# Performance work log

Hardware: AMD Instinct MI355X
Metric: run time of the kernel (lower is better)

Reference implementation:

```python
import jax, jax.numpy as jnp
from jax import lax
import numpy as np

D_MODEL = 1024
BATCH = 16
SEQ = 2048
DEPTH = 4

CTX_LEN = 256
GRID_W = 64
EPS = 1e-6
ROPE_BASE = 10000.0
Q_BLOCK = 128

MLA_HEADS = 8
MLA_Q_RANK = 384
MLA_KV_RANK = 256
MLA_NOPE = 64
MLA_ROPE = 32
MLA_V = 64
MLA_SCALE = (MLA_NOPE + MLA_ROPE) ** -0.5

GLA_HEADS = 4
GLA_DK = 64
GLA_DV = 128
GLA_GATE_RANK = 16
GLA_GATE_TAU = 16.0
GLA_CHUNK = 64
GLA_QK_W = GLA_HEADS * GLA_DK
GLA_V_W = GLA_HEADS * GLA_DV

NA_HEADS = 8
NA_HEAD_DIM = 64
NA_KH = 8
NA_KW = 16
NA_W = NA_HEADS * NA_HEAD_DIM
NA_SCALE = NA_HEAD_DIM ** -0.5

FFN_HIDDEN = ((8 * D_MODEL + 3 * 256 - 1) // (3 * 256)) * 256

N_BRANCH = 3
MLA_OUT_W = MLA_HEADS * MLA_V
A_SPLITS = (MLA_Q_RANK, MLA_KV_RANK, MLA_ROPE)
B_SPLITS = (GLA_QK_W, GLA_QK_W, GLA_V_W, GLA_V_W, GLA_GATE_RANK, GLA_GATE_RANK)
C_SPLITS = (NA_W, NA_W, NA_W)
GROUP_SPLITS = (sum(A_SPLITS), sum(B_SPLITS), sum(C_SPLITS), N_BRANCH * D_MODEL)
IN_WIDTH = sum(GROUP_SPLITS)


def split_cols(z, sizes):
    idx = np.cumsum(sizes)[:-1].tolist()
    return jnp.split(z, idx, axis=-1)


def rms_norm(x, w):
    xf = x.astype(jnp.float32)
    y = xf * lax.rsqrt(jnp.mean(xf * xf, axis=-1, keepdims=True) + EPS)
    return (y * w.astype(jnp.float32)).astype(x.dtype)


def modulate(h, shift, scale):
    return h * (1 + scale) + shift


def to_heads(t, n_heads):
    b, l, w = t.shape
    return t.reshape(b, l, n_heads, w // n_heads).transpose(0, 2, 1, 3)


def from_heads(t):
    b, h, l, d = t.shape
    return t.transpose(0, 2, 1, 3).reshape(b, l, h * d)


def axial_rope_tables(length):
    t = jnp.arange(length)
    rows = (t // GRID_W).astype(jnp.float32)
    cols = (t % GRID_W).astype(jnp.float32)
    n_freq = MLA_ROPE // 4
    inv_freq = ROPE_BASE ** (-jnp.arange(n_freq, dtype=jnp.float32) / n_freq)
    ang = jnp.concatenate([rows[:, None] * inv_freq, cols[:, None] * inv_freq], axis=-1)
    return jnp.cos(ang), jnp.sin(ang)


def apply_rope(x, cos, sin):
    half = x.shape[-1] // 2
    x1, x2 = x[..., :half], x[..., half:]
    cos = cos.astype(x.dtype)
    sin = sin.astype(x.dtype)
    return jnp.concatenate([x1 * cos - x2 * sin, x1 * sin + x2 * cos], axis=-1)


def dense_attend(q, k, v):
    s = jnp.einsum('bhqd,bhkd->bhqk', q, k).astype(jnp.float32)
    p = jax.nn.softmax(s, axis=-1).astype(v.dtype)
    return jnp.einsum('bhqk,bhkd->bhqd', p, v)


def mla_queries(a, q_norm_w, w_q_up):
    q_down = a[..., :MLA_Q_RANK]
    q = to_heads(rms_norm(q_down, q_norm_w) @ w_q_up, MLA_HEADS)
    return q[..., :MLA_NOPE], q[..., MLA_NOPE:]


def mla_keys(a, kv_norm_w, w_kv_up):
    _, kv_down, k_rope = split_cols(a, A_SPLITS)
    kv = to_heads(rms_norm(kv_down, kv_norm_w) @ w_kv_up, MLA_HEADS)
    return kv[..., :MLA_NOPE], k_rope, kv[..., MLA_NOPE:]


def mla_attend(q_nope, q_rope, k_nope, k_rope, v):
    s = (jnp.einsum('bhqd,bhkd->bhqk', q_nope, k_nope)
         + jnp.einsum('bhqr,bkr->bhqk', q_rope, k_rope)).astype(jnp.float32) * MLA_SCALE
    p = jax.nn.softmax(s, axis=-1).astype(v.dtype)
    return jnp.einsum('bhqk,bhkd->bhqd', p, v)


def mla_mixer(a_lat, a_ctx, q_norm_w, kv_norm_w, w_q_up, w_kv_up, cos, sin, need_ctx_out):
    qn, qr = mla_queries(a_lat, q_norm_w, w_q_up)
    qr = apply_rope(qr, cos, sin)
    kn, kr, v = mla_keys(a_lat, kv_norm_w, w_kv_up)
    kr = apply_rope(kr, cos, sin)
    kn_c, kr_c, v_c = mla_keys(a_ctx, kv_norm_w, w_kv_up)
    kn_all = jnp.concatenate([kn, kn_c], axis=2)
    kr_all = jnp.concatenate([kr, kr_c], axis=1)
    v_all = jnp.concatenate([v, v_c], axis=2)
    b, h, l, _ = qn.shape
    nb = l // Q_BLOCK

    def blocks(t):
        return t.reshape(b, h, nb, Q_BLOCK, t.shape[-1]).transpose(2, 0, 1, 3, 4)

    o = lax.map(lambda qb: mla_attend(qb[0], qb[1], kn_all, kr_all, v_all), (blocks(qn), blocks(qr)))
    o = o.transpose(1, 2, 0, 3, 4).reshape(b, h, l, MLA_V)
    y_lat = from_heads(o)
    y_ctx = None
    if need_ctx_out:
        qn_c, qr_c = mla_queries(a_ctx, q_norm_w, w_q_up)
        y_ctx = from_heads(mla_attend(qn_c, qr_c, kn_c, kr_c, v_c))
    return y_lat, y_ctx


def gla_chunked(q, k, v, log_a, s0):
    b, h, l, _ = q.shape
    dv = v.shape[-1]
    n = l // GLA_CHUNK

    def ch(t):
        return t.reshape(b, h, n, GLA_CHUNK, t.shape[-1])

    q, k, v, log_a = ch(q), ch(k), ch(v), ch(log_a)
    cum = jnp.cumsum(log_a, axis=3)
    last = cum[:, :, :, -1:, :]
    q_dec = q * jnp.exp(cum)
    k_inv = k * jnp.exp(-cum)
    k_end = k * jnp.exp(last - cum)
    lower = jnp.tril(jnp.ones((GLA_CHUNK, GLA_CHUNK), dtype=bool))
    att = jnp.where(lower, jnp.einsum('bhncd,bhnsd->bhncs', q_dec, k_inv), 0.0)
    o_intra = jnp.einsum('bhncs,bhnse->bhnce', att, v)
    kv_chunk = jnp.einsum('bhncd,bhnce->bhnde', k_end, v)
    decay = jnp.exp(last[:, :, :, 0, :])

    def step(state, inp):
        dec, kv = inp
        return dec[..., None] * state + kv, state

    s_final, s_prev = lax.scan(step, s0, (jnp.moveaxis(decay, 2, 0), jnp.moveaxis(kv_chunk, 2, 0)))
    s_prev = jnp.moveaxis(s_prev, 0, 2)
    o_inter = jnp.einsum('bhncd,bhnde->bhnce', q_dec, s_prev)
    return (o_intra + o_inter).reshape(b, h, l, dv), s_final


def gla_bidir(q, k, v, la_f, la_b, s0_f, s0_b):
    o_f, s_f = gla_chunked(q, k, v, la_f, s0_f)
    flip = lambda t: jnp.flip(t, axis=2)
    o_b, s_b = gla_chunked(flip(q), flip(k), flip(v), flip(la_b), s0_b)
    return o_f + flip(o_b), s_f, s_b


def gla_log_decay(lr, w_up, b_up):
    z = (lr @ w_up + b_up).astype(jnp.float32)
    return to_heads(jax.nn.log_sigmoid(z) / GLA_GATE_TAU, GLA_HEADS)


def gla_mixer(b_lat, b_ctx, w_gate_f, b_gate_f, w_gate_b, b_gate_b, norm_w, need_ctx_out):
    def prep(t):
        q, k, v, g, lr_f, lr_b = split_cols(t, B_SPLITS)
        q = to_heads(q, GLA_HEADS).astype(jnp.float32) * (GLA_DK ** -0.5)
        k = to_heads(k, GLA_HEADS).astype(jnp.float32)
        v = to_heads(v, GLA_HEADS).astype(jnp.float32)
        return q, k, v, g, gla_log_decay(lr_f, w_gate_f, b_gate_f), gla_log_decay(lr_b, w_gate_b, b_gate_b)

    def finish(o, g):
        o = rms_norm(o.transpose(0, 2, 1, 3), norm_w)
        b, l = o.shape[0], o.shape[1]
        return o.reshape(b, l, GLA_V_W).astype(g.dtype) * jax.nn.silu(g)

    q_c, k_c, v_c, g_c, laf_c, lab_c = prep(b_ctx)
    s0 = jnp.zeros((q_c.shape[0], GLA_HEADS, GLA_DK, GLA_DV), jnp.float32)
    o_c, s_f, s_b = gla_bidir(q_c, k_c, v_c, laf_c, lab_c, s0, s0)
    q, k, v, g, laf, lab = prep(b_lat)
    o_l, _, _ = gla_bidir(q, k, v, laf, lab, s_f, s_b)
    y_ctx = finish(o_c, g_c) if need_ctx_out else None
    return finish(o_l, g), y_ctx


def na_mixer(c_lat, c_ctx, rpb, need_ctx_out):
    q, k, v = [to_heads(t, NA_HEADS) for t in split_cols(c_lat, C_SPLITS)]
    q_c, k_c, v_c = [to_heads(t, NA_HEADS) for t in split_cols(c_ctx, C_SPLITS)]
    b, h, l, d = q.shape
    rows = l // GRID_W
    kh = min(NA_KH, rows)
    grid = lambda t: t.reshape(b, h, rows, GRID_W, d)
    qg, kg, vg = grid(q * NA_SCALE), grid(k), grid(v)
    col = jnp.arange(GRID_W)
    col_start = jnp.clip(col - NA_KW // 2, 0, GRID_W - NA_KW)
    col_mask = (col[None, :] >= col_start[:, None]) & (col[None, :] < col_start[:, None] + NA_KW)
    col_off = jnp.clip(col[None, :] - col[:, None] + NA_KW - 1, 0, 2 * NA_KW - 2)
    band = kh * GRID_W

    def row_attend(r):
        r0 = jnp.clip(r - kh // 2, 0, rows - kh)
        kb = lax.dynamic_slice_in_dim(kg, r0, kh, axis=2)
        vb = lax.dynamic_slice_in_dim(vg, r0, kh, axis=2)
        qr = lax.dynamic_index_in_dim(qg, r, axis=2, keepdims=False)
        row_off = r0 + jnp.arange(kh) - r + NA_KH - 1
        bias = rpb[:, row_off[:, None, None], col_off[None, :, :]].transpose(0, 2, 1, 3)
        s_band = jnp.einsum('bhqd,bhrkd->bhqrk', qr, kb).astype(jnp.float32) + bias.astype(jnp.float32)
        s_band = jnp.where(col_mask[:, None, :], s_band, -jnp.inf)
        s_ctx = jnp.einsum('bhqd,bhkd->bhqk', qr, k_c).astype(jnp.float32)
        s = jnp.concatenate([s_band.reshape(b, h, GRID_W, band), s_ctx], axis=-1)
        p = jax.nn.softmax(s, axis=-1).astype(v.dtype)
        p_band = p[..., :band].reshape(b, h, GRID_W, kh, GRID_W)
        return (jnp.einsum('bhqrk,bhrkd->bhqd', p_band, vb)
                + jnp.einsum('bhqk,bhkd->bhqd', p[..., band:], v_c))

    o = lax.map(row_attend, jnp.arange(rows))
    y_lat = o.transpose(1, 0, 3, 2, 4).reshape(b, l, h * d)
    y_ctx = from_heads(dense_attend(q_c * NA_SCALE, k_c, v_c)) if need_ctx_out else None
    return y_lat, y_ctx


def merge_branches(ya, yb, yc, gates, w_a_o, w_b_o, w_c_o, w_out):
    ga, gb, gc = jnp.split(jax.nn.sigmoid(gates), N_BRANCH, axis=-1)
    return (ga * (ya @ w_a_o) + gb * (yb @ w_b_o) + gc * (yc @ w_c_o)) @ w_out


def swiglu(u, w_ffn_in, w_ffn_out):
    gate, up = jnp.split(u @ w_ffn_in, 2, axis=-1)
    return (jax.nn.silu(gate) * up) @ w_ffn_out


def hybrid_layer(h, hc, mod, modc, norm1_w, w_in, mla_q_norm_w, mla_kv_norm_w, mla_w_q_up, mla_w_kv_up,
                 gla_w_gate_f, gla_b_gate_f, gla_w_gate_b, gla_b_gate_b, gla_norm_w, na_rpb,
                 w_a_o, w_b_o, w_c_o, w_out, norm2_w, w_ffn_in, w_ffn_out, cos, sin, need_ctx_out):
    sh1, sc1, g1, sh2, sc2, g2 = mod
    csh1, csc1, cg1, csh2, csc2, cg2 = modc
    z = modulate(rms_norm(h, norm1_w), sh1, sc1) @ w_in
    zc = modulate(rms_norm(hc, norm1_w), csh1, csc1) @ w_in
    a, bb, cc, gates = split_cols(z, GROUP_SPLITS)
    a_c, bb_c, cc_c, gates_c = split_cols(zc, GROUP_SPLITS)
# ... rest of the reference not shown
```

## Files before the change

kernel.hip:

```cpp
#include <hip/hip_runtime.h>
#include <hip/hip_cooperative_groups.h>
#include <stdint.h>
#include <cstdio>
namespace cg = cooperative_groups;

typedef unsigned short bf16_t;
typedef short bf16x8 __attribute__((ext_vector_type(8)));
typedef float f32x4 __attribute__((ext_vector_type(4)));
typedef unsigned u32x4 __attribute__((ext_vector_type(4)));
typedef unsigned u32x2 __attribute__((ext_vector_type(2)));
#define DEVI __device__ __forceinline__

constexpr int D = 1024, SEQ = 2048, CTXL = 256, DEPTH = 4, NBATCH = 16;
constexpr int HB = 8;
constexpr int ML = HB * SEQ;
constexpr int MC = HB * CTXL;
constexpr int MH = ML + MC;
constexpr int INW = 6848, FFH = 2816;
constexpr int KVP = SEQ + CTXL;
constexpr int ZQD = 0, ZKVD = 384, ZKR = 640, ZGQ = 672, ZGK = 928, ZGG = 1184, ZLRF = 1696, ZLRB = 1712, ZNQ = 1728, ZNK = 2240, ZW = 2752;
constexpr int ZN = 3840;
constexpr float EPS = 1e-6f;
constexpr float LOG2E = 1.4426950408889634f;

struct P {
  const float *x, *c, *ctx, *c_ctx, *w_mod, *b_mod, *norm1_w, *w_in, *qn_w, *kvn_w, *wq_up, *wkv_up, *wgf, *bgf, *wgb, *bgb, *gla_nw, *rpb,
      *w_a_o, *w_b_o, *w_c_o, *w_out, *norm2_w, *w_ffn_in, *w_ffn_out, *final_w;
  float* out;
  bf16_t *WinA, *WinG, *Wq, *Wkv, *Wa, *Wb, *Wc, *Wout, *Wfi, *Wfo;
  float *mod, *ropec, *ropes, *hc;
  bf16_t *u, *z, *Qm, *Km, *Vtm, *Vtn, *Vtg;
  bf16_t* Sg;
  float* dec;
  bf16_t *ya, *yb, *yc, *mbuf, *act;
  unsigned* bar;
};

DEVI unsigned cvt_pk(float lo, float hi) { unsigned r; asm volatile("v_cvt_pk_bf16_f32 %0, %1, %2" : "=v"(r) : "v"(lo), "v"(hi)); return r; }
DEVI int otid8() { int t = threadIdx.x; asm volatile("" : "+v"(t)); return t; }
DEVI int otid() { return otid8() & 255; }
DEVI int osub() { return __builtin_amdgcn_readfirstlane(otid8() >> 8); }
DEVI int vbid() { return blockIdx.x * 2 + osub(); }
DEVI int vnb() { return gridDim.x * 2; }
DEVI float bf2f(bf16_t h) { return __uint_as_float(((unsigned)h) << 16); }
DEVI float bflo(unsigned w) { return __uint_as_float(w << 16); }
DEVI float bfhi(unsigned w) { return __uint_as_float(w & 0xffff0000u); }
DEVI bf16_t f2bf(float f) { return (bf16_t)(cvt_pk(f, 0.f) & 0xffffu); }
DEVI uint2 pack4(f32x4 v) { uint2 r; r.x = cvt_pk(v[0], v[1]); r.y = cvt_pk(v[2], v[3]); return r; }
DEVI float sigmoidf_(float x) { return __builtin_amdgcn_rcpf(1.f + __expf(-x)); }
DEVI f32x4 mfma16(bf16x8 a, bf16x8 b, f32x4 c) { return __builtin_amdgcn_mfma_f32_16x16x32_bf16(a, b, c, 0, 0, 0); }
DEVI float sumsq8(uint4 v) {
  float s = 0.f, t;
  t = bflo(v.x); s += t * t; t = bfhi(v.x); s += t * t; t = bflo(v.y); s += t * t; t = bfhi(v.y); s += t * t;
  t = bflo(v.z); s += t * t; t = bfhi(v.z); s += t * t; t = bflo(v.w); s += t * t; t = bfhi(v.w); s += t * t;
  return s;
}
DEVI float xrow16_max(float x) {
  auto s_ = __builtin_amdgcn_permlane16_swap(__float_as_uint(x), __float_as_uint(x), false, false);
  x = fmaxf(__uint_as_float(s_[0]), __uint_as_float(s_[1]));
  auto t_ = __builtin_amdgcn_permlane32_swap(__float_as_uint(x), __float_as_uint(x), false, false);
  return fmaxf(__uint_as_float(t_[0]), __uint_as_float(t_[1]));
}
DEVI void row_bp(int r, int& bl, int& pos) {
  if (r < ML) { bl = r >> 11; pos = r & 2047; } else { int rc = r - ML; bl = rc >> 8; pos = SEQ + (rc & 255); }
}


#define XB_TMO      128
#define XB_XCNT(j)  (256  + 64 * (j))
#define XB_XSUB(j)  (1280 + 64 * (j))
#define XB_XGEN(j)  (2304 + 64 * (j))
#define XB_TOP      3328
#define XB_TOPGEN   3392
#define XCD_BAR_WORDS 3456
#define XB_SPIN_CAP (1u << 22)
#define LAS __attribute__((address_space(3)))
DEVI unsigned xb_ld(unsigned* p) { return __hip_atomic_load(p, __ATOMIC_RELAXED, __HIP_MEMORY_SCOPE_AGENT); }
DEVI unsigned xb_add(unsigned* p, unsigned v) { return __hip_atomic_fetch_add(p, v, __ATOMIC_RELAXED, __HIP_MEMORY_SCOPE_AGENT); }
DEVI unsigned xb_xcc_id() { return (unsigned)__builtin_amdgcn_s_getreg((3 << 11) | 20) & 0xFu; }
#define XB_SPIN(cond, bar) do { unsigned _sp = 0; while (cond) { __builtin_amdgcn_s_sleep(1); \
    if ((++_sp & 255u) == 0u) { if (xb_ld(&(bar)[XB_TMO])) break; if (_sp > XB_SPIN_CAP) { atomicAdd(&(bar)[XB_TMO], 1u); break; } } } } while (0)
struct XcdBarrier { unsigned* bar; unsigned x; volatile LAS unsigned* st; };
DEVI XcdBarrier xcd_barrier_post(unsigned* bar, volatile LAS unsigned* st) {
// ... 69 lines not shown
    const int ko_ = (kt_) * 32;                                                                                                       \
    _Pragma("unroll") for (int i = 0; i < AF; ++i)                                                                                    \
        __builtin_amdgcn_global_load_lds((const unsigned*)(ag + (size_t)(64 * i) * lda + ko_), (LAS unsigned*)(sb_ + i * 4096), 16, 0, 0); \
    if (AH && lowhalf)                                                                                                                \
      __builtin_amdgcn_global_load_lds((const unsigned*)(ag + (size_t)(64 * AF) * lda + ko_), (LAS unsigned*)(sb_ + AF * 4096), 16, 0, 0); \
    _Pragma("unroll") for (int i = 0; i < 2; ++i)                                                                                     \
        __builtin_amdgcn_global_load_lds((const unsigned*)(bg + (size_t)(64 * i) * ldb + ko_), (LAS unsigned*)(sb_ + BM * 64 + i * 4096), 16, 0, 0); \
  }
  const int nk = K >> 5;
  DMA_ISSUE(0, 0)
  if (nk > 1) DMA_ISSUE(1, 1)
  int st = 0, st2 = 2;
  for (int kt = 0; kt < nk; ++kt) {
    if (kt + 1 < nk) { if (AH && lowhalf) waitv<AF + 3>(); else waitv<AF + 2>(); }
    else waitv<0>();
    __builtin_amdgcn_s_barrier();
    if (kt + 2 < nk) DMA_ISSUE(st2, kt + 2)
    const unsigned char* Ac = smem + st * STAGE + (wm * MI * 16) * 64 + rofs;
    const unsigned char* Bc = smem + st * STAGE + BM * 64 + (wn * 64) * 64 + rofs;
    bf16x8 bfr[4];
#pragma unroll
    for (int ni = 0; ni < 4; ++ni) bfr[ni] = *(const bf16x8*)(Bc + ni * 1024);
    bf16x8 af[MI];
#pragma unroll
    for (int mi = 0; mi < MI; ++mi) af[mi] = *(const bf16x8*)(Ac + mi * 1024);
#pragma unroll
    for (int mi = 0; mi < MI; ++mi) {
#pragma unroll
      for (int ni = 0; ni < 4; ++ni) acc[mi][ni] = mfma16(bfr[ni], af[mi], acc[mi][ni]);
    }
    __builtin_amdgcn_sched_group_barrier(0x100, 6, 0);
#pragma unroll
    for (int mi = 0; mi < MI; ++mi) {
      __builtin_amdgcn_sched_group_barrier(0x008, 4, 0);
      if (mi + 2 < MI) __builtin_amdgcn_sched_group_barrier(0x100, 1, 0);
    }
    st = (st == 2) ? 0 : st + 1;
    st2 = (st2 == 2) ? 0 : st2 + 1;
  }
  __syncthreads();
}


template <int MI>
DEVI void gemm_dma8(const bf16_t* __restrict__ A, int lda, const bf16_t* __restrict__ Bt, int ldb, int K, f32x4 (&acc)[MI][4], unsigned char* smem) {
  constexpr int BM = MI * 32;
  static_assert(MI == 8 || MI == 9, "gemm_dma8: MI is 8 or 9");
  constexpr bool ODD = (MI == 9);
  constexpr int STAGE = (BM + 256) * 64;
  const int tid = otid8(), lane = tid & 63, wave = __builtin_amdgcn_readfirstlane(tid >> 6), wm = wave >> 2, wn = wave & 3;
  const int lr = tid >> 2, lc = (tid & 3) ^ ((-((lr >> 2) & 3)) & 3);
  const int fr = lane & 15, fq = lane >> 4;
  const int rofs = fr * 64 + ((fq ^ ((-((fr >> 2) & 3)) & 3)) * 16);
  const unsigned voa = (unsigned)(lr * lda + lc * 8) * 2u, vob = (unsigned)(lr * ldb + lc * 8) * 2u;
  __amdgpu_buffer_rsrc_t ra, rb;
  {
    const unsigned long long pa = (unsigned long long)A, pb = (unsigned long long)Bt;
    const unsigned long long ua = ((unsigned long long)__builtin_amdgcn_readfirstlane((unsigned)(pa >> 32)) << 32) | (unsigned)__builtin_amdgcn_readfirstlane((unsigned)pa);
    const unsigned long long ub = ((unsigned long long)__builtin_amdgcn_readfirstlane((unsigned)(pb >> 32)) << 32) | (unsigned)__builtin_amdgcn_readfirstlane((unsigned)pb);
    ra = __builtin_amdgcn_make_buffer_rsrc((void*)ua, (short)0, 0x7ffffff0, 0x00020000);
    rb = __builtin_amdgcn_make_buffer_rsrc((void*)ub, (short)0, 0x7ffffff0, 0x00020000);
  }
  const int slda = __builtin_amdgcn_readfirstlane(lda) * 256, sldb = __builtin_amdgcn_readfirstlane(ldb) * 256;
  unsigned char* ldst = smem + wave * 1024;
  const bool extra = ODD && (wave < 2);
#pragma unroll
  for (int mi = 0; mi < MI; ++mi)
#pragma unroll
    for (int ni = 0; ni < 4; ++ni) acc[mi][ni] = (f32x4){0.f, 0.f, 0.f, 0.f};
  asm volatile("s_waitcnt vmcnt(0)" ::: "memory");
  __syncthreads();
#define DMA8_ISSUE(stage_, kt_)                                                                                                       \
  {                                                                                                                                   \
    unsigned char* sb_ = ldst + (stage_) * STAGE;                                                                                     \
    const int ko_ = (kt_) * 32;                                                                                                       \
    _Pragma("unroll") for (int i = 0; i < 2; ++i)                                                                                     \
        __builtin_amdgcn_raw_ptr_buffer_load_lds(ra, (LAS void*)(sb_ + i * 8192), 16, voa, i * slda + ko_ * 2, 0, 0);                 \
    if (extra)                                                                                                                        \
      __builtin_amdgcn_raw_ptr_buffer_load_lds(ra, (LAS void*)(sb_ + 16384), 16, voa, 2 * slda + ko_ * 2, 0, 0);                      \
    _Pragma("unroll") for (int i = 0; i < 2; ++i)                                                                                     \
        __builtin_amdgcn_raw_ptr_buffer_load_lds(rb, (LAS void*)(sb_ + BM * 64 + i * 8192), 16, vob, i * sldb + ko_ * 2, 0, 0);       \
  }
#define WAIT_NEXT(kt_)                                                                  \
  {                                                                                     \
    if ((kt_) + 3 < nk) { if (extra) waitv<10>(); else waitv<8>(); }                    \
    else if ((kt_) + 2 < nk) { if (extra) waitv<5>(); else waitv<4>(); }                \
    else waitv<0>();                                                                    \
  }
  const int nk = K >> 5;
  DMA8_ISSUE(0, 0)
  DMA8_ISSUE(1, 1)
  DMA8_ISSUE(2, 2)
  if (extra) waitv<10>(); else waitv<8>();
  __builtin_amdgcn_s_barrier();
  if (wm == 1) __builtin_amdgcn_s_barrier();
  __builtin_amdgcn_sched_barrier(0);
  for (int kt = 0; kt < nk; ++kt) {
    const int st = kt & 3;
    if (kt + 3 < nk) DMA8_ISSUE((kt + 3) & 3, kt + 3)
    const unsigned char* Ac = smem + st * STAGE + (wm * MI * 16) * 64 + rofs;
    const unsigned char* Bc = smem + st * STAGE + BM * 64 + (wn * 64) * 64 + rofs;
    bf16x8 bfr[4], af[MI];
#pragma unroll
    for (int ni = 0; ni < 4; ++ni) bfr[ni] = *(const bf16x8*)(Bc + ni * 1024);
#pragma unroll
    for (int mi = 0; mi < MI; ++mi) af[mi] = *(const bf16x8*)(Ac + mi * 1024);
    if (wm == 1) {
      WAIT_NEXT(kt)
      asm volatile("s_waitcnt lgkmcnt(0)" ::: "memory");
    }
    __builtin_amdgcn_sched_barrier(0);
    __builtin_amdgcn_s_barrier();
    __builtin_amdgcn_sched_barrier(0);
#pragma unroll
    for (int mi = 0; mi < MI; ++mi) {
#pragma unroll
      for (int ni = 0; ni < 4; ++ni) acc[mi][ni] = mfma16(bfr[ni], af[mi], acc[mi][ni]);
    }
    if (wm == 0) WAIT_NEXT(kt)
    __builtin_amdgcn_sched_barrier(0);
    __builtin_amdgcn_s_barrier();
    __builtin_amdgcn_sched_barrier(0);
  }
  if (wm == 0) __builtin_amdgcn_s_barrier();
  __syncthreads();
}
#define FOR_ACC8(MI_, ACC_, ...)                                                                 \
  {                                                                                              \
    const int t__ = otid8(), l__ = t__ & 63, w__ = t__ >> 6, wm__ = w__ >> 2, wn__ = w__ & 3;    \
    _Pragma("unroll") for (int mi = 0; mi < MI_; ++mi) {                                         \
      _Pragma("unroll") for (int ni = 0; ni < 4; ++ni) {                                         \
        const int m = wm__ * MI_ * 16 + mi * 16 + (l__ & 15), n = wn__ * 64 + ni * 16 + (l__ >> 4) * 4; \
        f32x4 v = ACC_[mi][ni];                                                                  \
        __VA_ARGS__                                                                              \
// ... 81 lines not shown
  const int tid = otid();
  float* cact = (float*)smem;
  float* red = (float*)(smem + 40960);
  for (int it = vbid(); it < 4 * 96; it += vnb()) {
    const int l = it / 96, n0 = (it % 96) * 64;
    const int col = tid & 63, kg = tid >> 6;
    float acc[17];
#pragma unroll
    for (int b = 0; b < 17; ++b) acc[b] = 0.f;
    for (int pass = 0; pass < 2; ++pass) {
      __syncthreads();
      for (int e = tid; e < 512 * 17; e += 256) {
        const int kk = e & 511, b = e >> 9;
        const float v = (b < 16) ? p.c[b * D + pass * 512 + kk] : p.c_ctx[pass * 512 + kk];
        cact[kk * 20 + b] = v / (1.f + __expf(-v));
      }
      __syncthreads();
      const float* wp = p.w_mod + ((size_t)l * D + pass * 512 + kg * 128) * 6144 + n0 + col;
#pragma unroll 16
      for (int k = 0; k < 128; ++k) {
        const float w = wp[(size_t)k * 6144];
        const float* cp = cact + (kg * 128 + k) * 20;
#pragma unroll
        for (int b = 0; b < 17; ++b) acc[b] += cp[b] * w;
      }
    }
#pragma unroll
    for (int b = 0; b < 17; ++b) red[(kg * 17 + b) * 64 + col] = acc[b];
    __syncthreads();
    for (int e = tid; e < 17 * 64; e += 256) {
      const int b = e >> 6, cc = e & 63;
      const float v = red[(0 * 17 + b) * 64 + cc] + red[(1 * 17 + b) * 64 + cc] + red[(2 * 17 + b) * 64 + cc] + red[(3 * 17 + b) * 64 + cc];
      p.mod[((size_t)l * 17 + b) * 6144 + n0 + cc] = v + p.b_mod[l * 6144 + n0 + cc];
    }
  }
  for (int e = vbid() * 256 + tid; e < SEQ * 16; e += vnb() * 256) {
    const int t = e >> 4, j = e & 15, f = j & 7;
    const float pos = (j < 8) ? (float)(t >> 6) : (float)(t & 63);
    const float inv = powf(10000.0f, -(float)f / 8.0f);
    const float ang = pos * inv;
    p.ropec[e] = cosf(ang);
    p.ropes[e] = sinf(ang);
  }
}

DEVI void phase_norm(const P& p, int g, int layer, int which, const float* hl, const float* hcx, int Mrows) {
  const int tid = otid(), lane = tid & 63, wave = tid >> 6;
  const float* nw = (which ? p.norm2_w : p.norm1_w) + layer * D;
  const int stride = vnb() * 4;
  for (int r0 = vbid() * 4 + wave; r0 < Mrows; r0 += 2 * stride) {
    const int r1 = r0 + stride;
    const bool has1 = r1 < Mrows;
    const int rr1 = has1 ? r1 : r0;
    const float* h0 = (r0 < ML) ? hl + ((size_t)g * ML + r0) * D : hcx + ((size_t)g * MC + (r0 - ML)) * D;
    const float* h1 = (rr1 < ML) ? hl + ((size_t)g * ML + rr1) * D : hcx + ((size_t)g * MC + (rr1 - ML)) * D;
    f32x4 v0[4], v1[4];
#pragma unroll
    for (int i = 0; i < 4; ++i) { v0[i] = *(const f32x4*)(h0 + i * 256 + lane * 4); v1[i] = *(const f32x4*)(h1 + i * 256 + lane * 4); }
    float s0 = 0.f, s1 = 0.f;
#pragma unroll
    for (int i = 0; i < 4; ++i) {
      s0 += v0[i][0] * v0[i][0] + v0[i][1] * v0[i][1] + v0[i][2] * v0[i][2] + v0[i][3] * v0[i][3];
      s1 += v1[i][0] * v1[i][0] + v1[i][1] * v1[i][1] + v1[i][2] * v1[i][2] + v1[i][3] * v1[i][3];
    }
#pragma unroll
    for (int o = 1; o < 64; o <<= 1) { s0 += __shfl_xor(s0, o); s1 += __shfl_xor(s1, o); }
    const float rstd0 = rsqrtf(s0 * (1.f / D) + EPS), rstd1 = rsqrtf(s1 * (1.f / D) + EPS);
#pragma unroll
    for (int k = 0; k < 2; ++k) {
      if (k == 1 && !has1) break;
      const int r = k ? r1 : r0;
      const float rstd = k ? rstd1 : rstd0;
      const int b = (r < ML) ? g * HB + (r >> 11) : 16;
      const float* md = p.mod + ((size_t)layer * 17 + b) * 6144;
      const float* sh = md + (which ? 3072 : 0);
      const float* sc = md + (which ? 4096 : 1024);
      bf16_t* up = p.u + (size_t)r * D;
#pragma unroll
      for (int i = 0; i < 4; ++i) {
        const int c0 = i * 256 + lane * 4;
        const float4 w4 = *(const float4*)(nw + c0), s4 = *(const float4*)(sc + c0), h4 = *(const float4*)(sh + c0);
        const f32x4 v = k ? v1[i] : v0[i];
        f32x4 o;
        o[0] = v[0] * rstd * w4.x * (1.f + s4.x) + h4.x;
        o[1] = v[1] * rstd * w4.y * (1.f + s4.y) + h4.y;
        o[2] = v[2] * rstd * w4.z * (1.f + s4.z) + h4.z;
        o[3] = v[3] * rstd * w4.w * (1.f + s4.w) + h4.w;
        *(uint2*)(up + c0) = pack4(o);
      }
    }
  }
}

DEVI void phase_p1(const P& p, unsigned char* smem) {
  constexpr int MT = MH / 288, NT = ZN / 256;
  for (int it = blockIdx.x; it < MT * NT; it += gridDim.x) {
    const int mt = it % MT, nt = it / MT;
    const int m0 = mt * 288, n0 = nt * 256;
    f32x4 acc[9][4];
    gemm_dma8<9>(p.u + (size_t)m0 * D, D, p.WinA + (size_t)n0 * D, D, D, acc, smem);
    if (n0 < 2816) {
      FOR_ACC8(9, acc, {
        const int nn = n0 + n;
        if (nn >= ZNQ && nn < ZNQ + 512) v = v * (0.125f * LOG2E);
        if (nn < ZW) *(uint2*)(p.z + (size_t)(m0 + m) * ZW + nn) = pack4(v);
      })
    } else {
      FOR_ACC8(9, acc, {
        int bl, pos;
        row_bp(m0 + m, bl, pos);
        const int n1 = n0 + n - 2816;
// ... 601 lines not shown
#pragma unroll
        for (int mi = 0; mi < MI; ++mi)
#pragma unroll
          for (int ni = 0; ni < 4; ++ni) yscr[(mi * 4 + ni) * 512 + t8] = pack4(y[mi][ni]);
      }
      f32x4 g[MI][4];
      gemm_dma8<MI>(p.u + (size_t)m0 * D, D, p.WinG + (size_t)(br * 1024 + n0) * D, D, D, g, smem);
      {
        const int t8 = otid8(), l8 = t8 & 63, w8 = t8 >> 6, wm8 = w8 >> 2, wn8 = w8 & 3, fr8 = l8 & 15, fq8 = l8 >> 4;
        u32x2 yw[2][4], mw[2][4];
        bf16_t* mpp[2];
#define P5_LOAD(mi_, s_)                                                                                    \
        {                                                                                                   \
          mpp[s_] = p.mbuf + (size_t)(m0 + wm8 * MI * 16 + (mi_) * 16 + fr8) * D + n0 + wn8 * 64 + fq8 * 4; \
          _Pragma("unroll") for (int ni = 0; ni < 4; ++ni) {                                                \
            const uint2 a_ = ld_own(yscr + ((mi_) * 4 + ni) * 512 + t8);                                    \
            yw[s_][ni] = (u32x2){a_.x, a_.y};                                                               \
            if (br > 0) { const uint2 b_ = ld_own(mpp[s_] + ni * 16); mw[s_][ni] = (u32x2){b_.x, b_.y}; }   \
            else mw[s_][ni] = (u32x2){0u, 0u};                                                              \
          }                                                                                                 \
        }
        P5_LOAD(0, 0)
#pragma unroll
        for (int mi = 0; mi < MI; ++mi) {
          if (mi + 1 < MI) { if (mi & 1) P5_LOAD(mi + 1, 0) else P5_LOAD(mi + 1, 1) }
#pragma unroll
          for (int ni = 0; ni < 4; ++ni) {
            const f32x4 v = g[mi][ni];
            const u32x2 y2 = yw[mi & 1][ni], m2 = mw[mi & 1][ni];
            f32x4 outv;
            outv[0] = sigmoidf_(v[0]) * bflo(y2[0]) + bflo(m2[0]); outv[1] = sigmoidf_(v[1]) * bfhi(y2[0]) + bfhi(m2[0]);
            outv[2] = sigmoidf_(v[2]) * bflo(y2[1]) + bflo(m2[1]); outv[3] = sigmoidf_(v[3]) * bfhi(y2[1]) + bfhi(m2[1]);
            *(uint2*)(mpp[mi & 1] + ni * 16) = pack4(outv);
          }
        }
      }
    }
  }
}

template <int MI>
DEVI void phase_res(const P& p, int g, int layer, const bf16_t* A, int K, const bf16_t* W, int gate_off, const float* hl, const float* hcx, int Mrows,
                    unsigned char* smem) {
  constexpr int BM = MI * 32;
  const int MT = Mrows / BM;
  for (int it = blockIdx.x; it < MT * 4; it += gridDim.x) {
    const int mt = it % MT, nt = it / MT, m0 = mt * BM, n0 = nt * 256;
    f32x4 acc[MI][4];
    gemm_dma8<MI>(A + (size_t)m0 * K, K, W + (size_t)n0 * K, K, K, acc, smem);
    {
      const int t8 = otid8(), l8 = t8 & 63, w8 = t8 >> 6, wm8 = w8 >> 2, wn8 = w8 & 3, fr8 = l8 & 15, fq8 = l8 >> 4;
      const int cb = n0 + wn8 * 64 + fq8 * 4;
      f32x4 hv[2][4], gv[2][4];
      float* dstp[2];
#define RES_LOAD(mi_, s_)                                                                                   \
      {                                                                                                     \
        const int r_ = m0 + wm8 * MI * 16 + (mi_) * 16 + fr8;                                               \
        const bool lat_ = r_ < ML;                                                                          \
        const size_t ro_ = lat_ ? ((size_t)g * ML + r_) * D : ((size_t)g * MC + (r_ - ML)) * D;            \
        const float* src_ = (lat_ ? hl : hcx) + ro_ + cb;                                                   \
        dstp[s_] = (lat_ ? p.out : p.hc) + ro_ + cb;                                                        \
        const int b_ = lat_ ? g * HB + (r_ >> 11) : 16;                                                     \
        const float* gp_ = p.mod + ((size_t)layer * 17 + b_) * 6144 + gate_off + cb;                        \
        _Pragma("unroll") for (int ni = 0; ni < 4; ++ni) { hv[s_][ni] = *(const f32x4*)(src_ + ni * 16); gv[s_][ni] = *(const f32x4*)(gp_ + ni * 16); } \
      }
      RES_LOAD(0, 0)
#pragma unroll
      for (int mi = 0; mi < MI; ++mi) {
        if (mi + 1 < MI) { if (mi & 1) RES_LOAD(mi + 1, 0) else RES_LOAD(mi + 1, 1) }
#pragma unroll
        for (int ni = 0; ni < 4; ++ni) *(f32x4*)(dstp[mi & 1] + ni * 16) = hv[mi & 1][ni] + gv[mi & 1][ni] * acc[mi][ni];
      }
    }
  }
}

template <int MI>
DEVI void phase_p7(const P& p, int Mrows, unsigned char* smem) {
  constexpr int BM = MI * 32;
  const int MT = Mrows / BM;
  for (int it = blockIdx.x; it < MT * 22; it += gridDim.x) {
    const int mt = it % MT, nt = it / MT, m0 = mt * BM, n0 = nt * 256;
    f32x4 acc[MI][4];
    gemm_dma8<MI>(p.u + (size_t)m0 * D, D, p.Wfi + (size_t)n0 * D, D, D, acc, smem);
    const int tid = otid8(), lane = tid & 63, wave = tid >> 6, wm = wave >> 2, wn = wave & 3, fr = lane & 15, fq = lane >> 4;
#pragma unroll
    for (int mi = 0; mi < MI; ++mi) {
      const int r = m0 + wm * MI * 16 + mi * 16 + fr;
#pragma unroll
      for (int ni = 0; ni < 2; ++ni) {
        f32x4 a;
#pragma unroll
        for (int j = 0; j < 4; ++j) { const float gv = acc[mi][ni][j]; a[j] = gv * __builtin_amdgcn_rcpf(1.f + __expf(-gv)) * acc[mi][ni + 2][j]; }
        *(uint2*)(p.act + (size_t)r * FFH + nt * 128 + wn * 32 + ni * 16 + fq * 4) = pack4(a);
      }
    }
  }
}

DEVI void phase_final(const P& p) {
  const int tid = otid(), lane = tid & 63, wave = tid >> 6;
  const int stride = vnb() * 4, NR = NBATCH * SEQ;
  for (int r0 = vbid() * 4 + wave; r0 < NR; r0 += 2 * stride) {
    const int r1 = r0 + stride;
    const bool has1 = r1 < NR;
    float* h0 = p.out + (size_t)r0 * D;
    float* h1 = p.out + (size_t)(has1 ? r1 : r0) * D;
    f32x4 v0[4], v1[4];
#pragma unroll
    for (int i = 0; i < 4; ++i) { v0[i] = *(const f32x4*)(h0 + i * 256 + lane * 4); v1[i] = *(const f32x4*)(h1 + i * 256 + lane * 4); }
    float s0 = 0.f, s1 = 0.f;
#pragma unroll
    for (int i = 0; i < 4; ++i) {
      s0 += v0[i][0] * v0[i][0] + v0[i][1] * v0[i][1] + v0[i][2] * v0[i][2] + v0[i][3] * v0[i][3];
      s1 += v1[i][0] * v1[i][0] + v1[i][1] * v1[i][1] + v1[i][2] * v1[i][2] + v1[i][3] * v1[i][3];
    }
#pragma unroll
    for (int o = 1; o < 64; o <<= 1) { s0 += __shfl_xor(s0, o); s1 += __shfl_xor(s1, o); }
    const float rstd0 = rsqrtf(s0 * (1.f / D) + EPS), rstd1 = rsqrtf(s1 * (1.f / D) + EPS);
#pragma unroll
    for (int i = 0; i < 4; ++i) {
      const float4 w4 = *(const float4*)(p.final_w + i * 256 + lane * 4);
      const f32x4 wv = {w4.x, w4.y, w4.z, w4.w};
      *(f32x4*)(h0 + i * 256 + lane * 4) = v0[i] * rstd0 * wv;
      if (has1) *(f32x4*)(h1 + i * 256 + lane * 4) = v1[i] * rstd1 * wv;
    }
  }
}

constexpr int SUBLDS = 60416;
constexpr int DYN_LDS = 4 * (288 + 256) * 64;
static_assert(2 * SUBLDS <= DYN_LDS, "LDS regions");
__global__ void __launch_bounds__(512, 2) fwd_megakernel(P p) {
  extern __shared__ __attribute__((aligned(16))) unsigned char smem[];
  __shared__ uint4 xb_words;
  cg::grid_group grid = cg::this_grid();
  if (threadIdx.x == 0) xb_words = make_uint4(0u, 0u, 0u, 0u);
  __syncthreads();
  XcdBarrier xb = xcd_barrier_post(p.bar, (volatile LAS unsigned*)&xb_words);
  unsigned char* smh = smem + osub() * SUBLDS;
  phase_prep(p, smh);
  for (int layer = 0; layer < DEPTH; ++layer) {
    if (layer > 0) xcd_barrier(xb);
    phase_conv(p, layer, smh);
    const bool need_ctx = layer < DEPTH - 1;
    const int Mres = need_ctx ? MH : ML;
    for (int g = 0; g < 2; ++g) {
      const float* hl = layer == 0 ? p.x : p.out;
      const float* hcx = layer == 0 ? p.ctx : p.hc;
      if (layer == 0 && g == 0) {
        grid.sync();
        phase_norm(p, 0, 0, 0, p.x, p.ctx, MH);
      }
      xcd_barrier(xb);
      phase_p1(p, smem);
      xcd_barrier(xb);
      phase_p2(p, layer, smh);
      xcd_barrier(xb);
      phase_p3(p, layer, need_ctx, smh, 0, P3_SPLIT);
      xcd_barrier(xb);
      phase_p3(p, layer, need_ctx, smh, P3_SPLIT, 1 << 30);
      xcd_barrier(xb);
      if (need_ctx) phase_p5x<9>(p, MH, smem); else phase_p5x<8>(p, ML, smem);
      xcd_barrier(xb);
      if (need_ctx) phase_res<9>(p, g, layer, p.mbuf, D, p.Wout, 2048, hl, hcx, MH, smem); else phase_res<8>(p, g, layer, p.mbuf, D, p.Wout, 2048, hl, hcx, ML, smem);
      xcd_barrier(xb);
      phase_norm(p, g, layer, 1, p.out, p.hc, Mres);
      xcd_barrier(xb);
      if (need_ctx) phase_p7<9>(p, MH, smem); else phase_p7<8>(p, ML, smem);
      xcd_barrier(xb);
      if (need_ctx) phase_res<9>(p, g, layer, p.act, FFH, p.Wfo, 5120, p.out, p.hc, MH, smem); else phase_res<8>(p, g, layer, p.act, FFH, p.Wfo, 5120, p.out, p.hc, ML, smem);
      if (g == 0) phase_norm(p, 1, layer, 0, hl, hcx, MH);
      else if (layer + 1 < DEPTH) phase_norm(p, 0, layer + 1, 0, p.out, p.hc, MH);
    }
  }
  xcd_barrier(xb);
  phase_final(p);
}

extern "C" void kernel_launch(void* const* d_in, const int* in_sizes, int n_in, void* d_out, int out_size, void* d_ws, size_t ws_size,
                              hipStream_t stream) {
  static int grid_blocks = 0;
  if (!grid_blocks) {
    int dev = 0, cus = 0, per_cu = 0;
    (void)hipGetDevice(&dev);
    (void)hipDeviceGetAttribute(&cus, hipDeviceAttributeMultiprocessorCount, dev);
    (void)hipFuncSetAttribute((const void*)fwd_megakernel, hipFuncAttributeMaxDynamicSharedMemorySize, DYN_LDS);
    (void)hipOccupancyMaxActiveBlocksPerMultiprocessor(&per_cu, fwd_megakernel, 512, DYN_LDS);
    if (per_cu > 1) per_cu = 1;
    if (per_cu < 1) per_cu = 1;
    grid_blocks = cus * per_cu;
  }
  P p{};
  const float** ip = (const float**)&p;
  for (int i = 0; i < 26; ++i) ip[i] = (const float*)d_in[i];
  p.out = (float*)d_out;
  unsigned char* w = (unsigned char*)d_ws;
  size_t off = 0;
  auto take = [&](size_t bytes) { unsigned char* r = w + off; off += (bytes + 255) & ~(size_t)255; return r; };
  p.WinA = (bf16_t*)take((size_t)ZN * D * 2);
  p.WinG = (bf16_t*)take((size_t)3072 * D * 2);
  p.Wq = (bf16_t*)take((size_t)768 * 384 * 2);
  p.Wkv = (bf16_t*)take((size_t)1024 * 256 * 2);
  p.Wa = (bf16_t*)take((size_t)D * 512 * 2);
  p.Wb = (bf16_t*)take((size_t)D * 512 * 2);
  p.Wc = (bf16_t*)take((size_t)D * 512 * 2);
  p.Wout = (bf16_t*)take((size_t)D * D * 2);
  p.Wfi = (bf16_t*)take((size_t)2 * FFH * D * 2);
  p.Wfo = (bf16_t*)take((size_t)D * FFH * 2);
  p.mod = (float*)take((size_t)DEPTH * 17 * 6144 * 4);
  p.ropec = (float*)take((size_t)SEQ * 16 * 4);
  p.ropes = (float*)take((size_t)SEQ * 16 * 4);
  p.hc = (float*)take((size_t)NBATCH * CTXL * D * 4);
  p.u = (bf16_t*)take((size_t)MH * D * 2);
  {
    const size_t zb = (size_t)MH * ZW * 2, ab = (size_t)MH * FFH * 2;
    unsigned char* r1 = take(zb > ab ? zb : ab);
    p.z = (bf16_t*)r1; p.act = (bf16_t*)r1;
  }
  {
    const size_t qb = (size_t)MH * 768 * 2, kb = (size_t)HB * 8 * KVP * 96 * 2;
    unsigned char* r2 = take(qb + kb);
    p.Qm = (bf16_t*)r2; p.Km = (bf16_t*)(r2 + qb); p.mbuf = (bf16_t*)r2;
  }
  p.Vtm = (bf16_t*)take((size_t)HB * 8 * 64 * KVP * 2);
  p.Vtn = (bf16_t*)take((size_t)HB * 8 * 64 * KVP * 2);
  p.Vtg = (bf16_t*)take((size_t)HB * 4 * 128 * KVP * 2);
  p.Sg = (bf16_t*)take((size_t)HB * 4 * 2 * 36 * 8192 * 2);
  p.dec = (float*)take((size_t)HB * 4 * 2 * 36 * 64 * 4);
  p.ya = (bf16_t*)take((size_t)MH * 512 * 2);
  p.yb = (bf16_t*)take((size_t)MH * 512 * 2);
  p.yc = (bf16_t*)take((size_t)MH * 512 * 2);
  p.bar = (unsigned*)take((size_t)XCD_BAR_WORDS * 4);
  if (off > ws_size) { fprintf(stderr, "workspace too small: need %zu have %zu\n", off, ws_size); return; }
  (void)hipMemsetAsync(p.bar, 0, (size_t)XCD_BAR_WORDS * 4, stream);
  void* args[] = {&p};
  hipError_t e = hipLaunchCooperativeKernel((void*)fwd_megakernel, dim3(grid_blocks), dim3(512), args, DYN_LDS, stream);
  if (e != hipSuccess) fprintf(stderr, "cooperative launch failed: %s (grid %d)\n", hipGetErrorString(e), grid_blocks);
}
```

Before: 11.15 ms.

## Store residual stream in bf16 and use global_load_lds in GEMM

Moves the residual hidden state for both latent and context tokens from fp32 buffers to new bf16 buffers. The residual-add, RMSNorm and final-norm phases now read and write bf16, roughly halving their memory traffic. Separately, the GEMM's async copies to LDS switch from buffer-resource loads to global_load_lds with plain pointers. Accumulating the residual in bf16 across layers loses precision and may hurt accuracy against the fp32 reference.

```diff
diff --git a/kernel.hip b/kernel.hip
--- a/kernel.hip
+++ b/kernel.hip
@@ -29,6 +29,7 @@
   float* out;
   bf16_t *WinA, *WinG, *Wq, *Wkv, *Wa, *Wb, *Wc, *Wout, *Wfi, *Wfo;
   float *mod, *ropec, *ropes, *hc;
+  bf16_t *hbl, *hbc;
   bf16_t *u, *z, *Qm, *Km, *Vtm, *Vtn, *Vtg;
   bf16_t* Sg;
   float* dec;
@@ -204,16 +205,8 @@
   const int lr = tid >> 2, lc = (tid & 3) ^ ((-((lr >> 2) & 3)) & 3);
   const int fr = lane & 15, fq = lane >> 4;
   const int rofs = fr * 64 + ((fq ^ ((-((fr >> 2) & 3)) & 3)) * 16);
-  const unsigned voa = (unsigned)(lr * lda + lc * 8) * 2u, vob = (unsigned)(lr * ldb + lc * 8) * 2u;
-  __amdgpu_buffer_rsrc_t ra, rb;
-  {
-    const unsigned long long pa = (unsigned long long)A, pb = (unsigned long long)Bt;
-    const unsigned long long ua = ((unsigned long long)__builtin_amdgcn_readfirstlane((unsigned)(pa >> 32)) << 32) | (unsigned)__builtin_amdgcn_readfirstlane((unsigned)pa);
-    const unsigned long long ub = ((unsigned long long)__builtin_amdgcn_readfirstlane((unsigned)(pb >> 32)) << 32) | (unsigned)__builtin_amdgcn_readfirstlane((unsigned)pb);
-    ra = __builtin_amdgcn_make_buffer_rsrc((void*)ua, (short)0, 0x7ffffff0, 0x00020000);
-    rb = __builtin_amdgcn_make_buffer_rsrc((void*)ub, (short)0, 0x7ffffff0, 0x00020000);
-  }
-  const int slda = __builtin_amdgcn_readfirstlane(lda) * 256, sldb = __builtin_amdgcn_readfirstlane(ldb) * 256;
+  const bf16_t* ag = A + (size_t)lr * lda + lc * 8;
+  const bf16_t* bg = Bt + (size_t)lr * ldb + lc * 8;
   unsigned char* ldst = smem + wave * 1024;
   const bool extra = ODD && (wave < 2);
 #pragma unroll
@@ -227,11 +220,11 @@
     unsigned char* sb_ = ldst + (stage_) * STAGE;                                                                                     \
     const int ko_ = (kt_) * 32;                                                                                                       \
     _Pragma("unroll") for (int i = 0; i < 2; ++i)                                                                                     \
-        __builtin_amdgcn_raw_ptr_buffer_load_lds(ra, (LAS void*)(sb_ + i * 8192), 16, voa, i * slda + ko_ * 2, 0, 0);                 \
+        __builtin_amdgcn_global_load_lds((const unsigned*)(ag + (size_t)(128 * i) * lda + ko_), (LAS unsigned*)(sb_ + i * 8192), 16, 0, 0); \
     if (extra)                                                                                                                        \
-      __builtin_amdgcn_raw_ptr_buffer_load_lds(ra, (LAS void*)(sb_ + 16384), 16, voa, 2 * slda + ko_ * 2, 0, 0);                      \
+      __builtin_amdgcn_global_load_lds((const unsigned*)(ag + (size_t)256 * lda + ko_), (LAS unsigned*)(sb_ + 16384), 16, 0, 0);      \
     _Pragma("unroll") for (int i = 0; i < 2; ++i)                                                                                     \
-        __builtin_amdgcn_raw_ptr_buffer_load_lds(rb, (LAS void*)(sb_ + BM * 64 + i * 8192), 16, vob, i * sldb + ko_ * 2, 0, 0);       \
+        __builtin_amdgcn_global_load_lds((const unsigned*)(bg + (size_t)(128 * i) * ldb + ko_), (LAS unsigned*)(sb_ + BM * 64 + i * 8192), 16, 0, 0); \
   }
 #define WAIT_NEXT(kt_)                                                                  \
   {                                                                                     \
@@ -419,11 +412,26 @@
     const int r1 = r0 + stride;
     const bool has1 = r1 < Mrows;
     const int rr1 = has1 ? r1 : r0;
-    const float* h0 = (r0 < ML) ? hl + ((size_t)g * ML + r0) * D : hcx + ((size_t)g * MC + (r0 - ML)) * D;
-    const float* h1 = (rr1 < ML) ? hl + ((size_t)g * ML + rr1) * D : hcx + ((size_t)g * MC + (rr1 - ML)) * D;
+    const size_t o0 = (r0 < ML) ? ((size_t)g * ML + r0) * D : ((size_t)g * MC + (r0 - ML)) * D;
+    const size_t o1 = (rr1 < ML) ? ((size_t)g * ML + rr1) * D : ((size_t)g * MC + (rr1 - ML)) * D;
     f32x4 v0[4], v1[4];
-#pragma unroll
-    for (int i = 0; i < 4; ++i) { v0[i] = *(const f32x4*)(h0 + i * 256 + lane * 4); v1[i] = *(const f32x4*)(h1 + i * 256 + lane * 4); }
+    if (hl) {
+      const float* h0 = ((r0 < ML) ? hl : hcx) + o0;
+      const float* h1 = ((rr1 < ML) ? hl : hcx) + o1;
+#pragma unroll
+      for (int i = 0; i < 4; ++i) { v0[i] = *(const f32x4*)(h0 + i * 256 + lane * 4); v1[i] = *(const f32x4*)(h1 + i * 256 + lane * 4); }
+    } else {
+      const bf16_t* h0 = ((r0 < ML) ? p.hbl : p.hbc) + o0;
+      const bf16_t* h1 = ((rr1 < ML) ? p.hbl : p.hbc) + o1;
+      u32x2 w0[4], w1[4];
+#pragma unroll
+      for (int i = 0; i < 4; ++i) { w0[i] = *(const u32x2*)(h0 + i * 256 + lane * 4); w1[i] = *(const u32x2*)(h1 + i * 256 + lane * 4); }
+#pragma unroll
+      for (int i = 0; i < 4; ++i) {
+        v0[i] = (f32x4){bflo(w0[i][0]), bfhi(w0[i][0]), bflo(w0[i][1]), bfhi(w0[i][1])};
+        v1[i] = (f32x4){bflo(w1[i][0]), bfhi(w1[i][0]), bflo(w1[i][1]), bfhi(w1[i][1])};
+      }
+    }
     float s0 = 0.f, s1 = 0.f;
 #pragma unroll
     for (int i = 0; i < 4; ++i) {
@@ -1131,24 +1139,33 @@
       const int t8 = otid8(), l8 = t8 & 63, w8 = t8 >> 6, wm8 = w8 >> 2, wn8 = w8 & 3, fr8 = l8 & 15, fq8 = l8 >> 4;
       const int cb = n0 + wn8 * 64 + fq8 * 4;
       f32x4 hv[2][4], gv[2][4];
-      float* dstp[2];
+      bf16_t* dstp[2];
 #define RES_LOAD(mi_, s_)                                                                                   \
       {                                                                                                     \
         const int r_ = m0 + wm8 * MI * 16 + (mi_) * 16 + fr8;                                               \
         const bool lat_ = r_ < ML;                                                                          \
         const size_t ro_ = lat_ ? ((size_t)g * ML + r_) * D : ((size_t)g * MC + (r_ - ML)) * D;            \
-        const float* src_ = (lat_ ? hl : hcx) + ro_ + cb;                                                   \
-        dstp[s_] = (lat_ ? p.out : p.hc) + ro_ + cb;                                                        \
+        dstp[s_] = (lat_ ? p.hbl : p.hbc) + ro_ + cb;                                                       \
         const int b_ = lat_ ? g * HB + (r_ >> 11) : 16;                                                     \
         const float* gp_ = p.mod + ((size_t)layer * 17 + b_) * 6144 + gate_off + cb;                        \
-        _Pragma("unroll") for (int ni = 0; ni < 4; ++ni) { hv[s_][ni] = *(const f32x4*)(src_ + ni * 16); gv[s_][ni] = *(const f32x4*)(gp_ + ni * 16); } \
+        if (hl) {                                                                                           \
+          const float* src_ = (lat_ ? hl : hcx) + ro_ + cb;                                                 \
+          _Pragma("unroll") for (int ni = 0; ni < 4; ++ni) { hv[s_][ni] = *(const f32x4*)(src_ + ni * 16); gv[s_][ni] = *(const f32x4*)(gp_ + ni * 16); } \
+        } else {                                                                                            \
+          const bf16_t* src_ = dstp[s_];                                                                    \
+          _Pragma("unroll") for (int ni = 0; ni < 4; ++ni) {                                                \
+            const u32x2 w_ = *(const u32x2*)(src_ + ni * 16);                                               \
+            hv[s_][ni] = (f32x4){bflo(w_[0]), bfhi(w_[0]), bflo(w_[1]), bfhi(w_[1])};                       \
+            gv[s_][ni] = *(const f32x4*)(gp_ + ni * 16);                                                    \
+          }                                                                                                 \
+        }                                                                                                   \
       }
       RES_LOAD(0, 0)
 #pragma unroll
       for (int mi = 0; mi < MI; ++mi) {
         if (mi + 1 < MI) { if (mi & 1) RES_LOAD(mi + 1, 0) else RES_LOAD(mi + 1, 1) }
 #pragma unroll
-        for (int ni = 0; ni < 4; ++ni) *(f32x4*)(dstp[mi & 1] + ni * 16) = hv[mi & 1][ni] + gv[mi & 1][ni] * acc[mi][ni];
+        for (int ni = 0; ni < 4; ++ni) *(uint2*)(dstp[mi & 1] + ni * 16) = pack4(hv[mi & 1][ni] + gv[mi & 1][ni] * acc[mi][ni]);
       }
     }
   }
@@ -1183,26 +1200,32 @@
   for (int r0 = vbid() * 4 + wave; r0 < NR; r0 += 2 * stride) {
     const int r1 = r0 + stride;
     const bool has1 = r1 < NR;
-    float* h0 = p.out + (size_t)r0 * D;
-    float* h1 = p.out + (size_t)(has1 ? r1 : r0) * D;
+    const int rr1 = has1 ? r1 : r0;
+    const bf16_t* h0 = p.hbl + (size_t)r0 * D;
+    const bf16_t* h1 = p.hbl + (size_t)rr1 * D;
+    u32x2 w0[4], w1[4];
+#pragma unroll
+    for (int i = 0; i < 4; ++i) { w0[i] = *(const u32x2*)(h0 + i * 256 + lane * 4); w1[i] = *(const u32x2*)(h1 + i * 256 + lane * 4); }
     f32x4 v0[4], v1[4];
-#pragma unroll
-    for (int i = 0; i < 4; ++i) { v0[i] = *(const f32x4*)(h0 + i * 256 + lane * 4); v1[i] = *(const f32x4*)(h1 + i * 256 + lane * 4); }
     float s0 = 0.f, s1 = 0.f;
 #pragma unroll
     for (int i = 0; i < 4; ++i) {
+      v0[i] = (f32x4){bflo(w0[i][0]), bfhi(w0[i][0]), bflo(w0[i][1]), bfhi(w0[i][1])};
+      v1[i] = (f32x4){bflo(w1[i][0]), bfhi(w1[i][0]), bflo(w1[i][1]), bfhi(w1[i][1])};
       s0 += v0[i][0] * v0[i][0] + v0[i][1] * v0[i][1] + v0[i][2] * v0[i][2] + v0[i][3] * v0[i][3];
       s1 += v1[i][0] * v1[i][0] + v1[i][1] * v1[i][1] + v1[i][2] * v1[i][2] + v1[i][3] * v1[i][3];
     }
 #pragma unroll
     for (int o = 1; o < 64; o <<= 1) { s0 += __shfl_xor(s0, o); s1 += __shfl_xor(s1, o); }
     const float rstd0 = rsqrtf(s0 * (1.f / D) + EPS), rstd1 = rsqrtf(s1 * (1.f / D) + EPS);
+    float* q0 = p.out + (size_t)r0 * D;
+    float* q1 = p.out + (size_t)rr1 * D;
 #pragma unroll
     for (int i = 0; i < 4; ++i) {
       const float4 w4 = *(const float4*)(p.final_w + i * 256 + lane * 4);
       const f32x4 wv = {w4.x, w4.y, w4.z, w4.w};
-      *(f32x4*)(h0 + i * 256 + lane * 4) = v0[i] * rstd0 * wv;
-      if (has1) *(f32x4*)(h1 + i * 256 + lane * 4) = v1[i] * rstd1 * wv;
+      *(f32x4*)(q0 + i * 256 + lane * 4) = v0[i] * rstd0 * wv;
+      if (has1) *(f32x4*)(q1 + i * 256 + lane * 4) = v1[i] * rstd1 * wv;
     }
   }
 }
@@ -1225,8 +1248,8 @@
     const bool need_ctx = layer < DEPTH - 1;
     const int Mres = need_ctx ? MH : ML;
     for (int g = 0; g < 2; ++g) {
-      const float* hl = layer == 0 ? p.x : p.out;
-      const float* hcx = layer == 0 ? p.ctx : p.hc;
+      const float* hl = layer == 0 ? p.x : nullptr;
+      const float* hcx = layer == 0 ? p.ctx : nullptr;
       if (layer == 0 && g == 0) {
         grid.sync();
         phase_norm(p, 0, 0, 0, p.x, p.ctx, MH);
@@ -1244,13 +1267,13 @@
       xcd_barrier(xb);
       if (need_ctx) phase_res<9>(p, g, layer, p.mbuf, D, p.Wout, 2048, hl, hcx, MH, smem); else phase_res<8>(p, g, layer, p.mbuf, D, p.Wout, 2048, hl, hcx, ML, smem);
       xcd_barrier(xb);
-      phase_norm(p, g, layer, 1, p.out, p.hc, Mres);
+      phase_norm(p, g, layer, 1, nullptr, nullptr, Mres);
       xcd_barrier(xb);
       if (need_ctx) phase_p7<9>(p, MH, smem); else phase_p7<8>(p, ML, smem);
       xcd_barrier(xb);
-      if (need_ctx) phase_res<9>(p, g, layer, p.act, FFH, p.Wfo, 5120, p.out, p.hc, MH, smem); else phase_res<8>(p, g, layer, p.act, FFH, p.Wfo, 5120, p.out, p.hc, ML, smem);
+      if (need_ctx) phase_res<9>(p, g, layer, p.act, FFH, p.Wfo, 5120, nullptr, nullptr, MH, smem); else phase_res<8>(p, g, layer, p.act, FFH, p.Wfo, 5120, nullptr, nullptr, ML, smem);
       if (g == 0) phase_norm(p, 1, layer, 0, hl, hcx, MH);
-      else if (layer + 1 < DEPTH) phase_norm(p, 0, layer + 1, 0, p.out, p.hc, MH);
+      else if (layer + 1 < DEPTH) phase_norm(p, 0, layer + 1, 0, nullptr, nullptr, MH);
     }
   }
   xcd_barrier(xb);
@@ -1290,7 +1313,9 @@
   p.mod = (float*)take((size_t)DEPTH * 17 * 6144 * 4);
   p.ropec = (float*)take((size_t)SEQ * 16 * 4);
   p.ropes = (float*)take((size_t)SEQ * 16 * 4);
-  p.hc = (float*)take((size_t)NBATCH * CTXL * D * 4);
+  p.hc = (float*)take(256);
+  p.hbl = (bf16_t*)take((size_t)NBATCH * SEQ * D * 2);
+  p.hbc = (bf16_t*)take((size_t)NBATCH * CTXL * D * 2);
   p.u = (bf16_t*)take((size_t)MH * D * 2);
   {
     const size_t zb = (size_t)MH * ZW * 2, ab = (size_t)MH * FFH * 2;
```

Result: no change. 10.96 ms (-1.7%).
